# Performance work log

Hardware: AMD Instinct MI355X
Metric: run time of the kernel (lower is better)

## Reference

```python
"""Hybrid decoder trunk: parallel head groups (Hymba-style) of stick-breaking attention and differential attention.

Each layer is one pre-RMSNorm mixer sub-layer. A single combined input projection produces the
q/k/v/gate columns of both head groups. The stick-breaking group has no positional encoding. The
differential group uses partial rotary on the first quarter of each q/k head dim. Each group's
output is multiplied by its own SiLU gate path, the groups are concatenated and passed through one
output projection, then added to the residual. A per-layer input embedding p[i] is then projected to
D_MODEL, gated by a sigmoid of the normalised residual, and added. A final RMSNorm closes the trunk.

Inputs:  x (BATCH, SEQ, D_MODEL) f32, p (DEPTH, BATCH, SEQ, 256) f32, plus weights.
Output:  (BATCH, SEQ, D_MODEL).
"""
import math
import jax, jax.numpy as jnp
from jax import lax
import numpy as np

D_MODEL = 2048
BATCH = 8
SEQ = 2048
DEPTH = 1

D_MIX = D_MODEL
SB_HEADS = 8
SB_HEAD_DIM = 128
SB_WIDTH = SB_HEADS * SB_HEAD_DIM
DF_HEADS = 8
DF_QK_DIM = 64
DF_V_DIM = 2 * DF_QK_DIM
DF_WIDTH = DF_HEADS * DF_V_DIM
ROPE_DIM = DF_QK_DIM // 4
ROPE_THETA = 500000.0
PLE_DIM = 256
Q_BLOCK = 128
NORM_EPS = 1e-6
SUBLN_EPS = 1e-5
LAMBDA_STD = 0.1
IN_SIZES = (SB_WIDTH, SB_WIDTH, SB_WIDTH, SB_WIDTH,
            DF_HEADS * 2 * DF_QK_DIM, DF_HEADS * 2 * DF_QK_DIM,
            DF_WIDTH, DF_WIDTH)
IN_COLS = sum(IN_SIZES)


def rmsnorm(x, g, eps=NORM_EPS):
    xf = x.astype(jnp.float32)
    y = xf * lax.rsqrt(jnp.mean(xf * xf, axis=-1, keepdims=True) + eps)
    return (y * g.astype(jnp.float32)).astype(x.dtype)


def partial_rope(x, pos):
    half = ROPE_DIM // 2
    inv_freq = ROPE_THETA ** (-jnp.arange(0, ROPE_DIM, 2, dtype=jnp.float32) / ROPE_DIM)
    ang = pos.astype(jnp.float32)[:, None] * inv_freq[None, :]
    cos = jnp.cos(ang)[:, None, None, :].astype(x.dtype)
    sin = jnp.sin(ang)[:, None, None, :].astype(x.dtype)
    x1 = x[..., :half]
    x2 = x[..., half:ROPE_DIM]
    rot = jnp.concatenate([x1 * cos - x2 * sin, x2 * cos + x1 * sin], axis=-1)
    return jnp.concatenate([rot, x[..., ROPE_DIM:]], axis=-1)


def stick_breaking_attention(q, k, v):
    """q, k, v: (B, S, H, D). A[t,s] = beta_ts * prod_{s<j<t}(1-beta_tj), s<t only."""
    B, S, H, Dh = q.shape
    nb = S // Q_BLOCK
    scale = Dh ** -0.5
    kpos = jnp.arange(S)
    qb = q.reshape(B, nb, Q_BLOCK, H, Dh).transpose(1, 0, 2, 3, 4)

    def block(args):
        qi, bi = args
        z = jnp.einsum('bqhd,bkhd->bhqk', qi, k).astype(jnp.float32) * scale
        qpos = bi * Q_BLOCK + jnp.arange(Q_BLOCK)
        mask = kpos[None, :] < qpos[:, None]
        log_not_beta = jnp.where(mask, -jax.nn.softplus(z), 0.0)
        later = lax.cumsum(log_not_beta, axis=3, reverse=True) - log_not_beta
        w = jnp.where(mask, jnp.exp(jax.nn.log_sigmoid(z) + later), 0.0)
        return jnp.einsum('bhqk,bkhd->bqhd', w.astype(v.dtype), v)

    out = lax.map(block, (qb, jnp.arange(nb)))
    return out.transpose(1, 0, 2, 3, 4).reshape(B, S, H, Dh)


def differential_attention(q, k, v, lam):
    """q, k: (B, S, H, 2, dq); v: (B, S, H, dv). (softmax1 - lam*softmax2) @ v, causal."""
    B, S, H, _, dq = q.shape
    nb = S // Q_BLOCK
    scale = dq ** -0.5
    kpos = jnp.arange(S)
    qb = q.reshape(B, nb, Q_BLOCK, H, 2, dq).transpose(1, 0, 2, 3, 4, 5)

    def block(args):
        qi, bi = args
        s = jnp.einsum('bqhcd,bkhcd->bhcqk', qi, k).astype(jnp.float32) * scale
        qpos = bi * Q_BLOCK + jnp.arange(Q_BLOCK)
        mask = kpos[None, :] <= qpos[:, None]
        pr = jax.nn.softmax(jnp.where(mask, s, -jnp.inf), axis=-1)
        a = pr[:, :, 0] - lam * pr[:, :, 1]
        return jnp.einsum('bhqk,bkhd->bqhd', a.astype(v.dtype), v)

    out = lax.map(block, (qb, jnp.arange(nb)))
    return out.transpose(1, 0, 2, 3, 4).reshape(B, S, H, v.shape[-1])


def setup_inputs(seed: int = 0) -> dict:
    key = jax.random.key(seed)
    ks = jax.random.split(key, 16)
    f32 = jnp.float32
    nrm = lambda k, shape, scale: jax.random.normal(k, shape, f32) * scale
    return {
        "x": nrm(ks[0], (BATCH, SEQ, D_MODEL), 1.0),
        "p": nrm(ks[1], (DEPTH, BATCH, SEQ, PLE_DIM), 1.0),
        "norm_mix_g": 1.0 + nrm(ks[2], (DEPTH, D_MODEL), 0.02),
        "w_in": nrm(ks[3], (DEPTH, D_MODEL, IN_COLS), D_MODEL ** -0.5),
        "lambda_q1": nrm(ks[4], (DEPTH, DF_QK_DIM), LAMBDA_STD),
        "lambda_k1": nrm(ks[5], (DEPTH, DF_QK_DIM), LAMBDA_STD),
        "lambda_q2": nrm(ks[6], (DEPTH, DF_QK_DIM), LAMBDA_STD),
        "lambda_k2": nrm(ks[7], (DEPTH, DF_QK_DIM), LAMBDA_STD),
        "subln_g": 1.0 + nrm(ks[8], (DEPTH, DF_V_DIM), 0.02),
        "w_out": nrm(ks[9], (DEPTH, D_MIX, D_MODEL), D_MIX ** -0.5),
        "norm_ple_g": 1.0 + nrm(ks[10], (DEPTH, D_MODEL), 0.02),
        "w_ple_gate": nrm(ks[11], (DEPTH, D_MODEL, D_MODEL), D_MODEL ** -0.5),
        "w_ple_proj": nrm(ks[12], (DEPTH, PLE_DIM, D_MODEL), PLE_DIM ** -0.5),
        "norm_final_g": 1.0 + nrm(ks[13], (D_MODEL,), 0.02),
    }


def reference(x, p, norm_mix_g, w_in, lambda_q1, lambda_k1, lambda_q2, lambda_k2, subln_g,
              w_out, norm_ple_g, w_ple_gate, w_ple_proj, norm_final_g):
    B, S, _ = x.shape
    pos = jnp.arange(S)
    split_at = [int(v) for v in np.cumsum(IN_SIZES)[:-1]]
    h = x
    for i in range(DEPTH):
        lambda_init = 0.8 - 0.6 * math.exp(-0.3 * i)
        hn = rmsnorm(h, norm_mix_g[i])
        proj = hn @ w_in[i]
        sb_q, sb_k, sb_v, sb_g, df_q, df_k, df_v, df_g = jnp.split(proj, split_at, axis=-1)

        sb_shape = (B, S, SB_HEADS, SB_HEAD_DIM)
        sb_out = stick_breaking_attention(sb_q.reshape(sb_shape), sb_k.reshape(sb_shape),
                                          sb_v.reshape(sb_shape)).reshape(B, S, SB_WIDTH)

        qk_shape = (B, S, DF_HEADS, 2, DF_QK_DIM)
        dq = partial_rope(df_q.reshape(qk_shape), pos)
        dk = partial_rope(df_k.reshape(qk_shape), pos)
        lam = (jnp.exp(jnp.sum(lambda_q1[i] * lambda_k1[i]).astype(jnp.float32))
               - jnp.exp(jnp.sum(lambda_q2[i] * lambda_k2[i]).astype(jnp.float32))
               + lambda_init)
        df_out = differential_attention(dq, dk, df_v.reshape(B, S, DF_HEADS, DF_V_DIM), lam)
        df_out = rmsnorm(df_out, subln_g[i], SUBLN_EPS) * (1.0 - lambda_init)
        df_out = df_out.reshape(B, S, DF_WIDTH)

        mixed = jnp.concatenate([sb_out * jax.nn.silu(sb_g), df_out * jax.nn.silu(df_g)], axis=-1)
        h = h + mixed @ w_out[i]

        gate = jax.nn.sigmoid(rmsnorm(h, norm_ple_g[i]) @ w_ple_gate[i])
        h = h + gate * (p[i] @ w_ple_proj[i])
    return rmsnorm(h, norm_final_g)
```

## Files before the change

### kernel.hip

```cpp
#include <hip/hip_runtime.h>
#include <hip/hip_cooperative_groups.h>
#include <cstdio>
#include <cstdint>
namespace cg = cooperative_groups;
#ifndef PROBE_DUP
#define PROBE_DUP 0
#endif
namespace pg8 {
#define PG8_LAS __attribute__((address_space(3)))
typedef unsigned short bf16_t;
typedef short bf16x8 __attribute__((ext_vector_type(8)));
typedef float f32x4 __attribute__((ext_vector_type(4)));
typedef unsigned u32x4 __attribute__((ext_vector_type(4)));
constexpr int BM = 256, BK = 64, HALF = 128, HTB = HALF * BK * 2  , STAGE_BYTES = 8 * HTB, NXCD = 8, WGM = 8;

__host__ __device__ __forceinline__ int lds_byte(int r, int c) { const int st = (r >> 4) * 2 + (c >> 5), rr = r & 15, cc = c & 31, ob = rr * 64 + cc * 2; return st * 1024 + (ob ^ (((ob >> 9) & 1) << 5)); }
__host__ __device__ __forceinline__ void stage_rc(int b, int& R, int& C) { const int st = b / 1024, sb = b % 1024, swz = sb ^ (((sb >> 9) & 1) << 5); R = (st >> 1) * 16 + swz / 64; C = (st & 1) * 32 + (swz % 64) / 2; }
__host__ __device__ __forceinline__ int perm32(int rho) { const int n = rho >> 4, i = rho & 15; return 8 * (i >> 2) + 4 * n + (i & 3); }

struct Unit { int pm, pn; };
struct Gemm { const bf16_t* A; const bf16_t* Bt; int M, N, K; };

struct StaticOrder {
    int nM, nN, nwg, G, c;
    __host__ __device__ void init(int M, int N, int G_, int c_) { nM = M / BM; nN = N / BM; nwg = nM * nN; G = G_; c = c_; }
    __host__ __device__ bool next(int i, Unit& u) const {
        const long L = (long)i * G + c; if (L >= nwg) return false;
        int wgid = (int)L; { const int q = nwg / NXCD, r = nwg % NXCD, xcd = wgid % NXCD, off = wgid / NXCD; wgid = (xcd < r ? xcd * (q + 1) : r * (q + 1) + (xcd - r) * q) + off; }
        const int nig = WGM * nN, gid = wgid / nig, fm = gid * WGM, gsz = (nM - fm) < WGM ? (nM - fm) : WGM;
        u.pm = fm + ((wgid % nig) % gsz); u.pn = (wgid % nig) / gsz; return true;
    }
    __device__ __forceinline__ void a_ready(const Unit&) const {}
    __device__ __forceinline__ void done(const Unit&) const {}
};

__device__ __forceinline__ unsigned cvt_pk_bf16(float lo, float hi) { unsigned r; asm volatile("v_cvt_pk_bf16_f32 %0, %1, %2" : "=v"(r) : "v"(lo), "v"(hi)); return r; }
typedef float f32x2 __attribute__((ext_vector_type(2)));
template <class Epi, class Sched, bool ALIGN_EPI = false, bool SP2 = false>
__device__ __forceinline__ void gemm_phase(PG8_LAS unsigned char* lds, const Gemm g, const Sched& S, const Epi& E) {
    const int tid = threadIdx.x, wid = __builtin_amdgcn_readfirstlane(tid >> 6), lane = tid & 63, wr = wid >> 2, wc = wid & 3, fr = lane & 15, fq = lane >> 4;
    const int K = g.K, nt = K / BK;
    unsigned voffA[2], voffB[2];
#pragma unroll
    for (int i = 0; i < 2; ++i) { int R, C; stage_rc(tid * 16 + i * 8192, R, C); const int Rb = Epi::PERM ? ((R & ~31) + perm32(R & 31)) : R;
        voffA[i] = (unsigned)(R * K + C) * 2u; voffB[i] = (unsigned)(Rb * K + C) * 2u; }
    const size_t kstep = (size_t)(BK * 2);
    const size_t hstep = (size_t)HALF * K * 2;
    const size_t tstep = 2 * hstep;
    const unsigned ldsw = (unsigned)wid * 1024u;
    const int aoff = lds_byte(wr * 64 + fr, fq * 8), boff = lds_byte(wc * 32 + fr, fq * 8);
#define PG8_SA(b, h) (((b) * 2 + (h)) * HTB)
#define PG8_SB(b, h) ((4 + (b) * 2 + (h)) * HTB)
#define PG8_STAGE(bufoff, gbase, voff) do { _Pragma("unroll") for (int _i = 0; _i < 2; ++_i) \
        __builtin_amdgcn_global_load_lds((const unsigned*)((const char*)(gbase) + (voff)[_i]), (PG8_LAS unsigned*)(lds + (bufoff) + ldsw + _i * 8192), 16, 0, 0); } while (0)
#define PG8_LDA(dst, b, h) do { _Pragma("unroll") for (int m = 0; m < 4; ++m) _Pragma("unroll") for (int k = 0; k < 2; ++k) dst[m][k] = *(const PG8_LAS bf16x8*)(lds + PG8_SA(b, h) + aoff + m * 2048 + k * 1024); } while (0)
#define PG8_LDB(dst, b, h) do { _Pragma("unroll") for (int n = 0; n < 2; ++n) _Pragma("unroll") for (int k = 0; k < 2; ++k) dst[n][k] = *(const PG8_LAS bf16x8*)(lds + PG8_SB(b, h) + boff + n * 2048 + k * 1024); } while (0)
#define PG8_MMA(ai, bj, At, Bt) do { __builtin_amdgcn_s_setprio(1); _Pragma("unroll") for (int m = 0; m < 4; ++m) _Pragma("unroll") for (int n = 0; n < 2; ++n) _Pragma("unroll") for (int k = 0; k < 2; ++k) \
        acc[ai][bj][m][n] = __builtin_amdgcn_mfma_f32_16x16x32_bf16(Bt[n][k], At[m][k], acc[ai][bj][m][n], 0, 0, 0); __builtin_amdgcn_s_setprio(0); } while (0)
#define PG8_WAIT_V(n) asm volatile("s_waitcnt vmcnt(" #n ")" ::: "memory")
#define PG8_WAIT_L(n) asm volatile("s_waitcnt lgkmcnt(" #n ")" ::: "memory")
#define PG8_BAR __builtin_amdgcn_s_barrier()
#define PG8_SCHED __builtin_amdgcn_sched_barrier(0)
    Unit cur, nxt; int ui = 0;
// ... 93 lines not shown
#define LAS __attribute__((address_space(3)))
typedef unsigned short bf16_t;
typedef short bf16x8 __attribute__((ext_vector_type(8)));
typedef float f32x4 __attribute__((ext_vector_type(4)));
typedef float f32x2 __attribute__((ext_vector_type(2)));
typedef float f32x16 __attribute__((ext_vector_type(16)));
typedef unsigned u32x4 __attribute__((ext_vector_type(4)));
typedef unsigned u32x2 __attribute__((ext_vector_type(2)));

constexpr int NTOK = 16384, DM = 2048, SEQ = 2048, NBATCH = 8, PLE = 256;
constexpr int NPROJ = 6144;
constexpr int PQ_SB = 0, PK_SB = 1024, PG_SB = 2048, PQ_DF = 3072, PK_DF = 4096, PG_DF = 5120;
constexpr float LOG2E = 1.4426950408889634f;
constexpr float SBQ_SCALE = 0.08838834764831845f * LOG2E;
constexpr float DFQ_SCALE = 0.125f * LOG2E;
constexpr float NORM_EPS = 1e-6f, SUBLN_EPS = 1e-5f;
constexpr float LAMBDA_INIT = 0.2f;

constexpr size_t MiB = 1u << 20;
constexpr size_t WS_CTL = 0;
constexpr size_t CTL_SS2 = 0, CTL_SS3 = 65536, CTL_LAM = 131072, CTL_ROPE = 262144;
constexpr size_t WS_WIN = 2 * MiB, WS_WOUT = 34 * MiB, WS_WGATE = 42 * MiB, WS_WPROJ = 50 * MiB, WS_PB = 52 * MiB;
constexpr size_t WS_XN = 64 * MiB, WS_MIXED = 64 * MiB;
constexpr size_t WS_PROJ = 128 * MiB, WS_VT = 320 * MiB, WS_END = 384 * MiB;
constexpr size_t WS_HB = 128 * MiB, WS_PLE = 192 * MiB;
constexpr size_t WS_H2B = 64 * MiB;

constexpr int LDS_BYTES = 131072 + 1024;

__device__ __forceinline__ unsigned cvt_pk(float lo, float hi) { unsigned r; asm volatile("v_cvt_pk_bf16_f32 %0, %1, %2" : "=v"(r) : "v"(lo), "v"(hi)); return r; }
__device__ __forceinline__ float bf_lo(unsigned w) { return __uint_as_float(w << 16); }
__device__ __forceinline__ float bf_hi(unsigned w) { return __uint_as_float(w & 0xffff0000u); }
__device__ __forceinline__ float wave_sum(float v) {
#pragma unroll
    for (int o = 1; o < 64; o <<= 1) v += __shfl_xor(v, o);
    return v;
}
__device__ __forceinline__ float fast_exp2(float x) { return __builtin_amdgcn_exp2f(x); }
__device__ __forceinline__ float fast_log2(float x) { return __builtin_amdgcn_logf(x); }
__device__ __forceinline__ float silu_f(float x) { return x * __builtin_amdgcn_rcpf(1.f + fast_exp2(-x * LOG2E)); }
__device__ __forceinline__ float sigmoid_f(float x) { return __builtin_amdgcn_rcpf(1.f + fast_exp2(-x * LOG2E)); }

namespace pg8 {
struct EpiBf16 {
    static constexpr bool PERM = true, AFTER_DRAIN = false;
    bf16_t* O; int ldc;
    __device__ __forceinline__ void operator()(const f32x4 (&acc)[2][2][4][2], const Unit& u, int wr, int wc, int fr, int fq) const {
        const int row0 = u.pm * BM + wr * 64 + fr; const int col0 = u.pn * BM + wc * 32 + 8 * fq;
#pragma unroll
        for (int ai = 0; ai < 2; ++ai)
#pragma unroll
            for (int m = 0; m < 4; ++m) { bf16_t* rowp = O + (size_t)(row0 + ai * HALF + m * 16) * ldc + col0;
#pragma unroll
                for (int bj = 0; bj < 2; ++bj) { const f32x4 v0 = acc[ai][bj][m][0], v1 = acc[ai][bj][m][1];
                    u32x4 w; w.x = cvt_pk_bf16(v0[0], v0[1]); w.y = cvt_pk_bf16(v0[2], v0[3]); w.z = cvt_pk_bf16(v1[0], v1[1]); w.w = cvt_pk_bf16(v1[2], v1[3]);
                    *(u32x4*)(rowp + bj * HALF) = w; } }
    }
};
struct EpiProj {
    static constexpr bool PERM = true, AFTER_DRAIN = false;
    bf16_t* O; const float* rope;
    __device__ __forceinline__ void operator()(const f32x4 (&acc)[2][2][4][2], const Unit& u, int wr, int wc, int fr, int fq) const {
        const int row0 = u.pm * BM + wr * 64 + fr; const int col0 = u.pn * BM + wc * 32 + 8 * fq;
        const int kind = u.pn >> 2;
        const bool dorope = (kind == 3 || kind == 4) && ((wc & 1) == 0) && (fq < 2);
        const float sc = kind == 0 ? SBQ_SCALE : (kind == 3 ? DFQ_SCALE : 1.f);
        const bool dosilu = (kind == 2 || kind == 5);
#pragma unroll
        for (int ai = 0; ai < 2; ++ai)
#pragma unroll
            for (int m = 0; m < 4; ++m) { const int row = row0 + ai * HALF + m * 16; bf16_t* rowp = O + (size_t)row * NPROJ + col0;
                f32x4 cs0 = {1.f, 0.f, 1.f, 0.f}, cs1 = {1.f, 0.f, 1.f, 0.f};
                if (dorope) { const f32x4* rp = (const f32x4*)(rope + ((size_t)(row & (SEQ - 1)) * 8 + 4 * fq) * 2); cs0 = rp[0]; cs1 = rp[1]; }
#pragma unroll
                for (int bj = 0; bj < 2; ++bj) { f32x4 v0 = acc[ai][bj][m][0], v1 = acc[ai][bj][m][1];
                    if (dorope) {
                        f32x4 a, b;
                        a[0] = v0[0] * cs0[0] - v0[1] * cs0[1]; a[1] = v0[1] * cs0[0] + v0[0] * cs0[1];
                        a[2] = v0[2] * cs0[2] - v0[3] * cs0[3]; a[3] = v0[3] * cs0[2] + v0[2] * cs0[3];
                        b[0] = v1[0] * cs1[0] - v1[1] * cs1[1]; b[1] = v1[1] * cs1[0] + v1[0] * cs1[1];
                        b[2] = v1[2] * cs1[2] - v1[3] * cs1[3]; b[3] = v1[3] * cs1[2] + v1[2] * cs1[3];
                        v0 = a; v1 = b; }
                    if (dosilu) {
#pragma unroll
                        for (int j = 0; j < 4; ++j) { v0[j] = silu_f(v0[j]); v1[j] = silu_f(v1[j]); } }
                    v0 = v0 * sc; v1 = v1 * sc;
                    u32x4 w; w.x = cvt_pk_bf16(v0[0], v0[1]); w.y = cvt_pk_bf16(v0[2], v0[3]); w.z = cvt_pk_bf16(v1[0], v1[1]); w.w = cvt_pk_bf16(v1[2], v1[3]);
                    *(u32x4*)(rowp + bj * HALF) = w; } }
    }
};
struct EpiRes {
    static constexpr bool PERM = false, AFTER_DRAIN = false;
    const float* x; bf16_t* hb; float* ss;
    __device__ __forceinline__ void operator()(const f32x4 (&acc)[2][2][4][2], const Unit& u, int wr, int wc, int fr, int fq) const {
        const int row0 = u.pm * BM + wr * 64 + fr; const int col0 = u.pn * BM + wc * 32 + 4 * fq;
#pragma unroll
        for (int ai = 0; ai < 2; ++ai)
#pragma unroll
            for (int m = 0; m < 4; ++m) { const int row = row0 + ai * HALF + m * 16; const size_t off = (size_t)row * DM + col0; float q = 0.f;
#pragma unroll
                for (int bj = 0; bj < 2; ++bj)
#pragma unroll
                    for (int n = 0; n < 2; ++n) { const size_t o2 = off + bj * HALF + n * 16; const f32x4 hv = *(const f32x4*)(x + o2) + acc[ai][bj][m][n];
                        u32x2 w; w.x = cvt_pk_bf16(hv[0], hv[1]); w.y = cvt_pk_bf16(hv[2], hv[3]); *(u32x2*)(hb + o2) = w;
                        q += (hv[0] * hv[0] + hv[1] * hv[1]) + (hv[2] * hv[2] + hv[3] * hv[3]); }
                q += __shfl_xor(q, 16); q += __shfl_xor(q, 32);
                if (fq == 0) atomicAdd(ss + row, q); }
    }
};
struct EpiGate {
    static constexpr bool PERM = false, AFTER_DRAIN = false;
// ... 5 lines not shown
#pragma unroll
            for (int m = 0; m < 4; ++m) { const int row = row0 + ai * HALF + m * 16; const size_t off = (size_t)row * DM + col0; float q = 0.f;
                const float rstd = rsqrtf(ss2[row] * (1.f / DM) + NORM_EPS);
#pragma unroll
                for (int bj = 0; bj < 2; ++bj)
#pragma unroll
                    for (int n = 0; n < 2; ++n) { const size_t o2 = off + bj * HALF + n * 16; const u32x2 hw = *(const u32x2*)(hb + o2); const f32x4 hv = {bf_lo(hw.x), bf_hi(hw.x), bf_lo(hw.y), bf_hi(hw.y)}; const u32x2 pw = *(const u32x2*)(ple + o2);
                        const f32x4 a = acc[ai][bj][m][n] * rstd; f32x4 h2;
                        h2[0] = hv[0] + sigmoid_f(a[0]) * bf_lo(pw.x); h2[1] = hv[1] + sigmoid_f(a[1]) * bf_hi(pw.x);
                        h2[2] = hv[2] + sigmoid_f(a[2]) * bf_lo(pw.y); h2[3] = hv[3] + sigmoid_f(a[3]) * bf_hi(pw.y);
                        u32x2 w2; w2.x = cvt_pk_bf16(h2[0], h2[1]); w2.y = cvt_pk_bf16(h2[2], h2[3]); *(u32x2*)(h2b + o2) = w2;
                        q += (h2[0] * h2[0] + h2[1] * h2[1]) + (h2[2] * h2[2] + h2[3] * h2[3]); }
                q += __shfl_xor(q, 16); q += __shfl_xor(q, 32);
                if (fq == 0) atomicAdd(ss3 + row, q); }
    }
};
}
namespace att {
constexpr int KP = 272, VP = 144, KT_BYTES = 64 * KP, VT_BYTES = 128 * VP, BUF_BYTES = KT_BYTES + VT_BYTES;
constexpr int FLAG_OFF = 2 * BUF_BYTES;
constexpr int XP = 132;
constexpr float R_DONE = 152.0f;

template <int MODE>
__device__ __forceinline__ void attn_unit(LAS unsigned char* lds, const bf16_t* __restrict__ PROJ, const bf16_t* __restrict__ VT, bf16_t* __restrict__ MIXED,
                                          int b, int hh, int qblk, float lam, const float* __restrict__ subln_g) {
    constexpr int QB = MODE == 0 ? 256 : 128;
    constexpr int NKS = MODE == 0 ? 8 : 4;
    const int tid = threadIdx.x, lane = tid & 63, r = lane & 31, h = lane >> 5;
    const int wid = __builtin_amdgcn_readfirstlane(tid >> 6);
    const int qg = MODE == 0 ? wid : (wid & 3), role = MODE == 0 ? 0 : (wid >> 2);
    const int Q0 = qblk * QB, q0w = Q0 + 32 * qg, tq = q0w + r;
    const size_t tokbase = (size_t)b * SEQ;
    const bf16_t* Kg = PROJ + tokbase * NPROJ + (MODE == 0 ? PK_SB : PK_DF) + hh * 128;
    const bf16_t* Vg = VT + (size_t)((MODE == 0 ? 0 : 1024) + hh * 128) * NTOK + tokbase;
    bf16x8 qf[NKS];
    { const bf16_t* qp = PROJ + (tokbase + tq) * NPROJ + (MODE == 0 ? PQ_SB + hh * 128 : PQ_DF + hh * 128 + role * 64) + 8 * h;
#pragma unroll
      for (int ks = 0; ks < NKS; ++ks) qf[ks] = *(const bf16x8*)(qp + 16 * ks); }
    f32x16 o[4];
#pragma unroll
    for (int d = 0; d < 4; ++d)
#pragma unroll
        for (int i = 0; i < 16; ++i) o[d][i] = 0.f;
    float R = 0.f, m_run = -1e30f, l_run = 0.f;
    const int kr0 = tid >> 4, kc = tid & 15, vr0 = tid >> 3, vc = tid & 7;
    const int vpos0 = 16 * (vc >> 1) + ((vc & 1) ? 4 : 0), vpos1 = 16 * (vc >> 1) + ((vc & 1) ? 12 : 8);
    const int kst = kr0 * KP + kc * 16, vst0 = KT_BYTES + vr0 * VP + vpos0 * 2, vst1 = KT_BYTES + vr0 * VP + vpos1 * 2;
    const bf16_t* kgl = Kg + (size_t)kr0 * NPROJ + kc * 8;
    const bf16_t* vgl = Vg + (size_t)vr0 * NTOK + vc * 8;
    u32x4 kreg[2], vreg[2];
#define ATT_LOAD(t) do { _Pragma("unroll") for (int i_ = 0; i_ < 2; ++i_) { \
        kreg[i_] = *(const u32x4*)(kgl + (size_t)((t) * 64 + 32 * i_) * NPROJ); \
        vreg[i_] = *(const u32x4*)(vgl + (size_t)(64 * i_) * NTOK + (t) * 64); } } while (0)
#define ATT_STORE(bo) do { _Pragma("unroll") for (int i_ = 0; i_ < 2; ++i_) { \
        *(LAS u32x4*)(lds + (bo) + kst + i_ * 32 * KP) = kreg[i_]; \
        *(LAS u32x2*)(lds + (bo) + vst0 + i_ * 64 * VP) = (u32x2){vreg[i_].x, vreg[i_].y}; \
        *(LAS u32x2*)(lds + (bo) + vst1 + i_ * 64 * VP) = (u32x2){vreg[i_].z, vreg[i_].w}; } } while (0)
    const int tl = (Q0 + QB - 1) >> 6;
    const int kfrag = r * KP + (role * 64 + 8 * h) * 2;
    const int vfrag = KT_BYTES + r * VP + (8 * h) * 2;
    volatile LAS int* flags = (volatile LAS int*)(lds + FLAG_OFF);
    __syncthreads();
    ATT_LOAD(tl); ATT_STORE(0);
    __syncthreads();
    int cur = 0, it = 0;
    bool wdone = false;
    for (int t = tl;; --t, ++it) {
        if (t > 0) ATT_LOAD(t - 1);
        const int k0 = 64 * t;
        const bool active = (MODE == 0) ? (!wdone && k0 <= q0w + 30) : (k0 <= q0w + 31);
        if (active) {
            const int bo = cur * BUF_BYTES;
            f32x16 s[2];
#pragma unroll
            for (int kb = 0; kb < 2; ++kb) {
#pragma unroll
                for (int i = 0; i < 16; ++i) s[kb][i] = 0.f;
#pragma unroll
                for (int ks = 0; ks < NKS; ++ks) {
                    const bf16x8 a = *(const LAS bf16x8*)(lds + bo + kfrag + kb * 32 * KP + ks * 32);
                    s[kb] = __builtin_amdgcn_mfma_f32_32x32x16_bf16(a, qf[ks], s[kb], 0, 0, 0);
                }
            }
            bf16x8 pf[2][2];
            if (MODE == 0) {
#pragma unroll
                for (int kbi = 0; kbi < 2; ++kbi) {
                    const int kb = 1 - kbi;
                    const int kbase = k0 + 32 * kb + 4 * h;
                    float c[16]; bool ok[16];
#pragma unroll
                    for (int i = 0; i < 16; ++i) {
                        const int key = kbase + 8 * (i >> 2) + (i & 3);
                        ok[i] = key < tq;
                        const float z = s[kb][i];
                        const float spv = fmaxf(z, 0.f) + fast_log2(1.f + fast_exp2(-fabsf(z)));
                        c[i] = ok[i] ? spv : 0.f;
                    }
                    float T[4], OT[4], pr[4], suf[4];
#pragma unroll
                    for (int g = 0; g < 4; ++g) { c[4 * g + 2] += c[4 * g + 3]; c[4 * g + 1] += c[4 * g + 2]; c[4 * g] += c[4 * g + 1]; T[g] = c[4 * g]; }
#pragma unroll
                    for (int g = 0; g < 4; ++g) { OT[g] = __shfl_xor(T[g], 32); pr[g] = T[g] + OT[g]; }
                    suf[3] = 0.f; suf[2] = pr[3]; suf[1] = suf[2] + pr[2]; suf[0] = suf[1] + pr[1];
                    float w[16];
#pragma unroll
                    for (int g = 0; g < 4; ++g) { const float off = R + suf[g] + (h == 0 ? OT[g] : 0.f);
#pragma unroll
                        for (int j = 0; j < 4; ++j) { const int i = 4 * g + j; const float e = fast_exp2(s[kb][i] - (off + c[i])); w[i] = ok[i] ? e : 0.f; } }
                    R += suf[0] + pr[0];
#pragma unroll
                    for (int sp = 0; sp < 2; ++sp) { u32x4 p; p.x = cvt_pk(w[8 * sp], w[8 * sp + 1]); p.y = cvt_pk(w[8 * sp + 2], w[8 * sp + 3]); p.z = cvt_pk(w[8 * sp + 4], w[8 * sp + 5]); p.w = cvt_pk(w[8 * sp + 6], w[8 * sp + 7]);
                        pf[kb][sp] = __builtin_bit_cast(bf16x8, p); }
                }
                wdone = __all(R >= R_DONE);
            } else {
                float mx = -1e30f;
#pragma unroll
                for (int kb = 0; kb < 2; ++kb) { const int kbase = k0 + 32 * kb + 4 * h;
#pragma unroll
                    for (int i = 0; i < 16; ++i) { const int key = kbase + 8 * (i >> 2) + (i & 3); const float v = (key <= tq) ? s[kb][i] : -1e30f; s[kb][i] = v; mx = fmaxf(mx, v); } }
                mx = fmaxf(mx, __shfl_xor(mx, 32));
                const float m_new = fmaxf(m_run, mx), alpha = fast_exp2(m_run - m_new);
                m_run = m_new;
                float ls = 0.f;
#pragma unroll
                for (int kb = 0; kb < 2; ++kb) {
#pragma unroll
                    for (int i = 0; i < 16; ++i) { const float p = fast_exp2(s[kb][i] - m_new); s[kb][i] = p; ls += p; }
#pragma unroll
                    for (int sp = 0; sp < 2; ++sp) { u32x4 p; p.x = cvt_pk(s[kb][8 * sp], s[kb][8 * sp + 1]); p.y = cvt_pk(s[kb][8 * sp + 2], s[kb][8 * sp + 3]); p.z = cvt_pk(s[kb][8 * sp + 4], s[kb][8 * sp + 5]); p.w = cvt_pk(s[kb][8 * sp + 6], s[kb][8 * sp + 7]);
                        pf[kb][sp] = __builtin_bit_cast(bf16x8, p); }
                }
                l_run = l_run * alpha + ls;
#pragma unroll
                for (int d = 0; d < 4; ++d)
#pragma unroll
                    for (int i = 0; i < 16; ++i) o[d][i] *= alpha;
            }
#pragma unroll
            for (int d = 0; d < 4; ++d)
#pragma unroll
                for (int kb = 0; kb < 2; ++kb)
#pragma unroll
                    for (int sp = 0; sp < 2; ++sp) {
                        const bf16x8 a = *(const LAS bf16x8*)(lds + bo + vfrag + d * 32 * VP + (32 * kb + 16 * sp) * 2);
                        o[d] = __builtin_amdgcn_mfma_f32_32x32x16_bf16(a, pf[kb][sp], o[d], 0, 0, 0);
                    }
        }
        if (t > 0) ATT_STORE((cur ^ 1) * BUF_BYTES);
        if (MODE == 0) { if (lane == 0) flags[(it & 1) * 8 + wid] = wdone ? 1 : 0; }
        __syncthreads();
        if (t == 0) break;
        if (MODE == 0) { int alld = 1;
#pragma unroll
            for (int w2 = 0; w2 < 8; ++w2) alld &= flags[(it & 1) * 8 + w2];
            if (alld) break; }
        cur ^= 1;
    }
#undef ATT_LOAD
#undef ATT_STORE
    const size_t tok = tokbase + tq;
    if (MODE == 0) {
        const bf16_t* gp = PROJ + tok * NPROJ + PG_SB + hh * 128 + 4 * h;
        bf16_t* op = MIXED + tok * DM + hh * 128 + 4 * h;
#pragma unroll
        for (int d = 0; d < 4; ++d)
#pragma unroll
            for (int g = 0; g < 4; ++g) { const u32x2 gw = *(const u32x2*)(gp + 32 * d + 8 * g);
// ... 58 lines not shown
__device__ __forceinline__ void rms_row_to_bf16(const float* __restrict__ xrow, const float* __restrict__ g, bf16_t* __restrict__ orow, int lane) {
    const f32x4* xr = (const f32x4*)xrow + lane; f32x4 v[8]; float s = 0.f;
#pragma unroll
    for (int j = 0; j < 8; ++j) { v[j] = xr[64 * j]; s += (v[j][0] * v[j][0] + v[j][1] * v[j][1]) + (v[j][2] * v[j][2] + v[j][3] * v[j][3]); }
    const float rstd = rsqrtf(wave_sum(s) * (1.f / DM) + NORM_EPS);
    const f32x4* gr = (const f32x4*)g + lane; u32x2* o8 = (u32x2*)orow + lane;
#pragma unroll
    for (int j = 0; j < 8; ++j) { const f32x4 gv = gr[64 * j]; u32x2 w; w.x = cvt_pk(v[j][0] * rstd * gv[0], v[j][1] * rstd * gv[1]); w.y = cvt_pk(v[j][2] * rstd * gv[2], v[j][3] * rstd * gv[3]); o8[64 * j] = w; }
}

struct Args { const float* in[14]; float* out; unsigned char* ws; };

__global__ void __launch_bounds__(512, 2) fwd_megakernel(Args a) {
    extern __shared__ __attribute__((aligned(16))) unsigned char lds_raw[];
    LAS unsigned char* lds = (LAS unsigned char*)lds_raw;
    cg::grid_group grid = cg::this_grid();
    const int tid = threadIdx.x, lane = tid & 63, wave = __builtin_amdgcn_readfirstlane(tid >> 6);
    const int G = gridDim.x, bx = blockIdx.x;
    const int vcu = (G % 8 == 0) ? (bx % 8) * (G / 8) + bx / 8 : bx;
    unsigned char* ws = a.ws;
    float* ss2 = (float*)(ws + WS_CTL + CTL_SS2); float* ss3 = (float*)(ws + WS_CTL + CTL_SS3); float* lamp = (float*)(ws + WS_CTL + CTL_LAM); float* rope = (float*)(ws + WS_CTL + CTL_ROPE);
    bf16_t* WIN = (bf16_t*)(ws + WS_WIN); bf16_t* WOUT = (bf16_t*)(ws + WS_WOUT); bf16_t* WGATE = (bf16_t*)(ws + WS_WGATE); bf16_t* WPROJ = (bf16_t*)(ws + WS_WPROJ);
    bf16_t* PB = (bf16_t*)(ws + WS_PB); bf16_t* XN = (bf16_t*)(ws + WS_XN); bf16_t* MIXED = (bf16_t*)(ws + WS_MIXED); bf16_t* PROJ = (bf16_t*)(ws + WS_PROJ);
    bf16_t* VT = (bf16_t*)(ws + WS_VT); bf16_t* HB = (bf16_t*)(ws + WS_HB); bf16_t* PLEB = (bf16_t*)(ws + WS_PLE); bf16_t* H2B = (bf16_t*)(ws + WS_H2B);
    const float* x = a.in[0]; float* out = a.out;

    for (int rep_ = 0; rep_ < ((PROBE_DUP & 1) ? 2 : 1); ++rep_) {
        if (rep_) __syncthreads();
        const int gw = bx * 8 + wave, NGW = G * 8; const int gt = bx * 512 + tid, NGT = G * 512;
        for (int i = gt; i < 2 * NTOK; i += NGT) ss2[i] = 0.f;
        if (gt == 0) { float s1 = 0.f, s2 = 0.f; for (int i = 0; i < 64; ++i) { s1 += a.in[4][i] * a.in[5][i]; s2 += a.in[6][i] * a.in[7][i]; } lamp[0] = expf(s1) - expf(s2) + LAMBDA_INIT; }
        for (int i = gt; i < SEQ * 8; i += NGT) { const int pos = i >> 3, f = i & 7;
            const float invf = (float)exp2(-(double)f * 0.125 * 18.931568569324174);
            const float angf = (float)pos * invf;
            const double tw = 6.283185307179586476925; double ang = (double)angf; ang -= tw * rint(ang / tw);
            rope[2 * i] = (float)cos(ang); rope[2 * i + 1] = (float)sin(ang); }
        LAS float* scr = (LAS float*)(lds + wave * 16384);
        constexpr int I_IN = (DM / 64) * (8192 / 32), I_SQ = (DM / 64) * (DM / 32), I_PR = (PLE / 64) * (DM / 32);
        for (int it = gw; it < I_IN + 2 * I_SQ + I_PR; it += NGW) {
            int rr = it;
            if (rr < I_IN) { p0_transpose_item<true>(a.in[3], DM, 8192, WIN, nullptr, scr, rr, lane); continue; } rr -= I_IN;
            if (rr < I_SQ) { p0_transpose_item<false>(a.in[9], DM, DM, WOUT, nullptr, scr, rr, lane); continue; } rr -= I_SQ;
            if (rr < I_SQ) { p0_transpose_item<false>(a.in[11], DM, DM, WGATE, a.in[10], scr, rr, lane); continue; } rr -= I_SQ;
            p0_transpose_item<false>(a.in[12], PLE, DM, WPROJ, nullptr, scr, rr, lane);
        }
        for (int m = gw; m < NTOK; m += NGW) rms_row_to_bf16(x + (size_t)m * DM, a.in[2], XN + (size_t)m * DM, lane);
        for (int i = gt; i < NTOK * PLE / 8; i += NGT) { const f32x4 v0 = ((const f32x4*)a.in[1])[2 * i], v1 = ((const f32x4*)a.in[1])[2 * i + 1];
            u32x4 w; w.x = cvt_pk(v0[0], v0[1]); w.y = cvt_pk(v0[2], v0[3]); w.z = cvt_pk(v1[0], v1[1]); w.w = cvt_pk(v1[2], v1[3]); ((u32x4*)PB)[i] = w; }
    }
    grid.sync();
    for (int rep_ = 0; rep_ < ((PROBE_DUP & 2) ? 2 : 1); ++rep_) {
        if (rep_) __syncthreads();
        { pg8::Gemm g{XN, WIN, NTOK, NPROJ, DM}; pg8::StaticOrder S; S.init(NTOK, NPROJ, G, bx); pg8::EpiProj E{PROJ, rope};
          pg8::gemm_phase<pg8::EpiProj, pg8::StaticOrder, true, true>(lds, g, S, E); }
        __syncthreads();
        { pg8::Gemm g{WIN + (size_t)NPROJ * DM, XN, 2048, NTOK, DM}; pg8::StaticOrder S; S.init(2048, NTOK, G, bx); pg8::EpiBf16 E{VT, NTOK};
          pg8::gemm_phase<pg8::EpiBf16, pg8::StaticOrder, true, true>(lds, g, S, E); }
    }
    grid.sync();
    for (int rep_ = 0; rep_ < ((PROBE_DUP & 4) ? 2 : 1); ++rep_) {
        const float lam = lamp[0];
        for (int su = vcu; su < 256; su += G) {
            const int bh = su >> 2, s = su & 3;
#pragma unroll 1
            for (int k = 0; k < 4; ++k) { const int qb = (k == 0) ? s : (k == 1) ? 7 - s : (k == 2) ? 8 + s : 15 - s;
                att::attn_unit<1>(lds, PROJ, VT, MIXED, bh >> 3, bh & 7, qb, lam, a.in[8]); }
        }
#pragma unroll 1
        for (int u = vcu; u < 512; u += G) att::attn_unit<0>(lds, PROJ, VT, MIXED, (u >> 3) >> 3, (u >> 3) & 7, u & 7, lam, a.in[8]);
    }
    grid.sync();
    {
        __syncthreads();
        { pg8::Gemm g{MIXED, WOUT, NTOK, DM, DM}; pg8::StaticOrder S; S.init(NTOK, DM, G, bx); pg8::EpiRes E{x, HB, ss2};
          pg8::gemm_phase<pg8::EpiRes, pg8::StaticOrder, true, true>(lds, g, S, E); }
        __syncthreads();
        { pg8::Gemm g{PB, WPROJ, NTOK, DM, PLE}; pg8::StaticOrder S; S.init(NTOK, DM, G, bx); pg8::EpiBf16 E{PLEB, DM};
          pg8::gemm_phase<pg8::EpiBf16, pg8::StaticOrder, true, true>(lds, g, S, E); }
    }
    grid.sync();
    {
        pg8::Gemm g{HB, WGATE, NTOK, DM, DM}; pg8::StaticOrder S; S.init(NTOK, DM, G, bx); pg8::EpiGate E{HB, H2B, PLEB, ss2, ss3};
        pg8::gemm_phase<pg8::EpiGate, pg8::StaticOrder, true, true>(lds, g, S, E);
    }
    grid.sync();
    {
        const int gw = bx * 8 + wave, NGW = G * 8; const f32x4* gr = (const f32x4*)a.in[13];
        for (int m = gw; m < NTOK; m += NGW) { const float rstd = rsqrtf(ss3[m] * (1.f / DM) + NORM_EPS); f32x4* orow = (f32x4*)(out + (size_t)m * DM); const u32x4* hrow = (const u32x4*)(H2B + (size_t)m * DM);
#pragma unroll
            for (int j = 0; j < 4; ++j) { const int c = lane + 64 * j; const u32x4 hw = hrow[c]; const f32x4 g0 = gr[2 * c], g1 = gr[2 * c + 1];
                orow[2 * c] = (f32x4){bf_lo(hw.x) * rstd * g0[0], bf_hi(hw.x) * rstd * g0[1], bf_lo(hw.y) * rstd * g0[2], bf_hi(hw.y) * rstd * g0[3]};
                orow[2 * c + 1] = (f32x4){bf_lo(hw.z) * rstd * g1[0], bf_hi(hw.z) * rstd * g1[1], bf_lo(hw.w) * rstd * g1[2], bf_hi(hw.w) * rstd * g1[3]}; } }
    }
}

extern "C" void kernel_launch(void* const* d_in, const int* in_sizes, int n_in, void* d_out, int out_size, void* d_ws, size_t ws_size, hipStream_t stream) {
    static int grid = 0;
    if (grid == 0) {
        if (n_in != 14 || out_size != NTOK * DM || ws_size < WS_END) { fprintf(stderr, "kernel_launch: unexpected shapes (n_in %d out %d ws %zu)\n", n_in, out_size, ws_size); grid = -1; return; }
        int dev = 0, cus = 0, per_cu = 0;
        (void)hipGetDevice(&dev); (void)hipDeviceGetAttribute(&cus, hipDeviceAttributeMultiprocessorCount, dev);
        (void)hipFuncSetAttribute((const void*)fwd_megakernel, hipFuncAttributeMaxDynamicSharedMemorySize, LDS_BYTES);
        (void)hipOccupancyMaxActiveBlocksPerMultiprocessor(&per_cu, (const void*)fwd_megakernel, 512, LDS_BYTES);
        if (per_cu < 1) { fprintf(stderr, "kernel_launch: occupancy query says %d blocks/CU\n", per_cu); per_cu = 1; }
        grid = cus * per_cu;
    }
    if (grid < 0) return;
    Args a{};
    for (int i = 0; i < 14; ++i) a.in[i] = (const float*)d_in[i];
// ... 6 lines not shown
```

Before: 1.295 ms.

## Write K and V in attention-tile-contiguous images and restructure attention scheduling

The projection epilogue now also writes the K columns of both head groups into a per-(group,batch,head) contiguous K image. The V-transpose GEMM gets a new epilogue that writes V pre-tiled in 64-token blocks. Attention tiles can then be loaded with fully contiguous 16-byte reads and single LDS stores, replacing strided gathers. The differential attention path also prefetches K and V fragments into registers with sched barriers, skips masking on fully unmasked blocks, and skips rescaling when alpha is 1. The work split changes to pair query blocks across heads, and the stick-breaking step is factored into a helper. This adds a 64 MiB workspace region and extra register pressure.

```diff
diff --git a/kernel.hip b/kernel.hip
--- a/kernel.hip
+++ b/kernel.hip
@@ -3,6 +3,7 @@
 #include <cstdio>
 #include <cstdint>
 namespace cg = cooperative_groups;
+__device__ __forceinline__ int opaque_tid() { int t = (int)threadIdx.x; asm volatile("" : "+v"(t)); return t; }
 #ifndef PROBE_DUP
 #define PROBE_DUP 0
 #endif
@@ -38,7 +39,7 @@
 typedef float f32x2 __attribute__((ext_vector_type(2)));
 template <class Epi, class Sched, bool ALIGN_EPI = false, bool SP2 = false>
 __device__ __forceinline__ void gemm_phase(PG8_LAS unsigned char* lds, const Gemm g, const Sched& S, const Epi& E) {
-    const int tid = threadIdx.x, wid = __builtin_amdgcn_readfirstlane(tid >> 6), lane = tid & 63, wr = wid >> 2, wc = wid & 3, fr = lane & 15, fq = lane >> 4;
+    const int tid = opaque_tid(), wid = __builtin_amdgcn_readfirstlane(tid >> 6), lane = tid & 63, wr = wid >> 2, wc = wid & 3, fr = lane & 15, fq = lane >> 4;
     const int K = g.K, nt = K / BK;
     unsigned voffA[2], voffB[2];
 #pragma unroll
@@ -178,7 +179,7 @@
 constexpr size_t CTL_SS2 = 0, CTL_SS3 = 65536, CTL_LAM = 131072, CTL_ROPE = 262144;
 constexpr size_t WS_WIN = 2 * MiB, WS_WOUT = 34 * MiB, WS_WGATE = 42 * MiB, WS_WPROJ = 50 * MiB, WS_PB = 52 * MiB;
 constexpr size_t WS_XN = 64 * MiB, WS_MIXED = 64 * MiB;
-constexpr size_t WS_PROJ = 128 * MiB, WS_VT = 320 * MiB, WS_END = 384 * MiB;
+constexpr size_t WS_PROJ = 128 * MiB, WS_VT = 320 * MiB, WS_KIMG = 384 * MiB, WS_END = 448 * MiB;
 constexpr size_t WS_HB = 128 * MiB, WS_PLE = 192 * MiB;
 constexpr size_t WS_H2B = 64 * MiB;
 
@@ -215,7 +216,7 @@
 };
 struct EpiProj {
     static constexpr bool PERM = true, AFTER_DRAIN = false;
-    bf16_t* O; const float* rope;
+    bf16_t* O; const float* rope; bf16_t* KI;
     __device__ __forceinline__ void operator()(const f32x4 (&acc)[2][2][4][2], const Unit& u, int wr, int wc, int fr, int fq) const {
         const int row0 = u.pm * BM + wr * 64 + fr; const int col0 = u.pn * BM + wc * 32 + 8 * fq;
         const int kind = u.pn >> 2;
@@ -226,6 +227,8 @@
         for (int ai = 0; ai < 2; ++ai)
 #pragma unroll
             for (int m = 0; m < 4; ++m) { const int row = row0 + ai * HALF + m * 16; bf16_t* rowp = O + (size_t)row * NPROJ + col0;
+                if (kind == 1 || kind == 4) {
+                    const int cw = col0 & 1023; rowp = KI + ((size_t)(((kind == 4 ? 8 : 0) + (row >> 11)) * 8 + (cw >> 7)) * SEQ + (row & (SEQ - 1))) * 128 + (cw & 127); }
                 f32x4 cs0 = {1.f, 0.f, 1.f, 0.f}, cs1 = {1.f, 0.f, 1.f, 0.f};
                 if (dorope) { const f32x4* rp = (const f32x4*)(rope + ((size_t)(row & (SEQ - 1)) * 8 + 4 * fq) * 2); cs0 = rp[0]; cs1 = rp[1]; }
 #pragma unroll
@@ -242,7 +245,25 @@
                         for (int j = 0; j < 4; ++j) { v0[j] = silu_f(v0[j]); v1[j] = silu_f(v1[j]); } }
                     v0 = v0 * sc; v1 = v1 * sc;
                     u32x4 w; w.x = cvt_pk_bf16(v0[0], v0[1]); w.y = cvt_pk_bf16(v0[2], v0[3]); w.z = cvt_pk_bf16(v1[0], v1[1]); w.w = cvt_pk_bf16(v1[2], v1[3]);
-                    *(u32x4*)(rowp + bj * HALF) = w; } }
+                    *(u32x4*)(rowp + ((kind == 1 || kind == 4) ? bj * SEQ * 128 : bj * HALF)) = w; } }
+    }
+};
+struct EpiVt {
+    static constexpr bool PERM = true, AFTER_DRAIN = false;
+    bf16_t* O;
+    __device__ __forceinline__ void operator()(const f32x4 (&acc)[2][2][4][2], const Unit& u, int wr, int wc, int fr, int fq) const {
+        const int row0 = u.pm * BM + wr * 64 + fr; const int col0 = u.pn * BM + wc * 32 + 8 * fq;
+        const int p0 = (fq & 1) ? 4 : 0, p1 = (fq & 1) ? 12 : 8;
+#pragma unroll
+        for (int ai = 0; ai < 2; ++ai)
+#pragma unroll
+            for (int m = 0; m < 4; ++m) { const int row = row0 + ai * HALF + m * 16; const int gh = row >> 7, d = row & 127;
+#pragma unroll
+                for (int bj = 0; bj < 2; ++bj) { const int col = col0 + bj * HALF; const int b = col >> 11, sq = col & (SEQ - 1);
+                    bf16_t* tp = O + ((size_t)((((gh >> 3) * 8 + b) * 8 + (gh & 7)) * 32 + (sq >> 6)) * 128 + d) * 64 + (sq & 48);
+                    const f32x4 v0 = acc[ai][bj][m][0], v1 = acc[ai][bj][m][1];
+                    u32x2 w0, w1; w0.x = cvt_pk_bf16(v0[0], v0[1]); w0.y = cvt_pk_bf16(v0[2], v0[3]); w1.x = cvt_pk_bf16(v1[0], v1[1]); w1.y = cvt_pk_bf16(v1[2], v1[3]);
+                    *(u32x2*)(tp + p0) = w0; *(u32x2*)(tp + p1) = w1; } }
     }
 };
 struct EpiRes {
@@ -294,18 +315,45 @@
 constexpr int XP = 132;
 constexpr float R_DONE = 152.0f;
 
+template <bool MASK>
+__device__ __forceinline__ void sb_block(const f32x16& sv, int kbase, int tq, int h, float& R, bf16x8 (&pf)[2]) {
+    float c[16];
+#pragma unroll
+    for (int i = 0; i < 16; ++i) {
+        const float z = sv[i];
+        const float spv = fmaxf(z, 0.f) + fast_log2(1.f + fast_exp2(-fabsf(z)));
+        c[i] = (!MASK || (kbase + 8 * (i >> 2) + (i & 3) < tq)) ? spv : 0.f;
+    }
+    float T[4], OT[4], pr[4], suf[4];
+#pragma unroll
+    for (int g = 0; g < 4; ++g) { c[4 * g + 2] += c[4 * g + 3]; c[4 * g + 1] += c[4 * g + 2]; c[4 * g] += c[4 * g + 1]; T[g] = c[4 * g]; }
+#pragma unroll
+    for (int g = 0; g < 4; ++g) { OT[g] = __shfl_xor(T[g], 32); pr[g] = T[g] + OT[g]; }
+    suf[3] = 0.f; suf[2] = pr[3]; suf[1] = suf[2] + pr[2]; suf[0] = suf[1] + pr[1];
+    float w[16];
+#pragma unroll
+    for (int g = 0; g < 4; ++g) { const float off = R + suf[g] + (h == 0 ? OT[g] : 0.f);
+#pragma unroll
+        for (int j = 0; j < 4; ++j) { const int i = 4 * g + j; const float e = fast_exp2(sv[i] - (off + c[i])); w[i] = (!MASK || (kbase + 8 * (i >> 2) + (i & 3) < tq)) ? e : 0.f; } }
+    R += suf[0] + pr[0];
+#pragma unroll
+    for (int sp = 0; sp < 2; ++sp) { u32x4 p; p.x = cvt_pk(w[8 * sp], w[8 * sp + 1]); p.y = cvt_pk(w[8 * sp + 2], w[8 * sp + 3]); p.z = cvt_pk(w[8 * sp + 4], w[8 * sp + 5]); p.w = cvt_pk(w[8 * sp + 6], w[8 * sp + 7]);
+        pf[sp] = __builtin_bit_cast(bf16x8, p); }
+}
+
 template <int MODE>
-__device__ __forceinline__ void attn_unit(LAS unsigned char* lds, const bf16_t* __restrict__ PROJ, const bf16_t* __restrict__ VT, bf16_t* __restrict__ MIXED,
+__device__ __forceinline__ void attn_unit(LAS unsigned char* lds, const bf16_t* __restrict__ PROJ, const bf16_t* __restrict__ KIMG, const bf16_t* __restrict__ VT, bf16_t* __restrict__ MIXED,
                                           int b, int hh, int qblk, float lam, const float* __restrict__ subln_g) {
     constexpr int QB = MODE == 0 ? 256 : 128;
     constexpr int NKS = MODE == 0 ? 8 : 4;
-    const int tid = threadIdx.x, lane = tid & 63, r = lane & 31, h = lane >> 5;
+    const int tid = opaque_tid(), lane = tid & 63, r = lane & 31, h = lane >> 5;
     const int wid = __builtin_amdgcn_readfirstlane(tid >> 6);
     const int qg = MODE == 0 ? wid : (wid & 3), role = MODE == 0 ? 0 : (wid >> 2);
     const int Q0 = qblk * QB, q0w = Q0 + 32 * qg, tq = q0w + r;
     const size_t tokbase = (size_t)b * SEQ;
-    const bf16_t* Kg = PROJ + tokbase * NPROJ + (MODE == 0 ? PK_SB : PK_DF) + hh * 128;
-    const bf16_t* Vg = VT + (size_t)((MODE == 0 ? 0 : 1024) + hh * 128) * NTOK + tokbase;
+    const int gbh = ((MODE == 0 ? 0 : 8) + b) * 8 + hh;
+    const bf16_t* Kg = KIMG + (size_t)gbh * SEQ * 128;
+    const bf16_t* Vg = VT + (size_t)gbh * 32 * 8192;
     bf16x8 qf[NKS];
     { const bf16_t* qp = PROJ + (tokbase + tq) * NPROJ + (MODE == 0 ? PQ_SB + hh * 128 : PQ_DF + hh * 128 + role * 64) + 8 * h;
 #pragma unroll
@@ -317,18 +365,16 @@
         for (int i = 0; i < 16; ++i) o[d][i] = 0.f;
     float R = 0.f, m_run = -1e30f, l_run = 0.f;
     const int kr0 = tid >> 4, kc = tid & 15, vr0 = tid >> 3, vc = tid & 7;
-    const int vpos0 = 16 * (vc >> 1) + ((vc & 1) ? 4 : 0), vpos1 = 16 * (vc >> 1) + ((vc & 1) ? 12 : 8);
-    const int kst = kr0 * KP + kc * 16, vst0 = KT_BYTES + vr0 * VP + vpos0 * 2, vst1 = KT_BYTES + vr0 * VP + vpos1 * 2;
-    const bf16_t* kgl = Kg + (size_t)kr0 * NPROJ + kc * 8;
-    const bf16_t* vgl = Vg + (size_t)vr0 * NTOK + vc * 8;
+    const int kst = kr0 * KP + kc * 16, vst = KT_BYTES + vr0 * VP + vc * 16;
+    const bf16_t* kgl = Kg + tid * 8;
+    const bf16_t* vgl = Vg + tid * 8;
     u32x4 kreg[2], vreg[2];
 #define ATT_LOAD(t) do { _Pragma("unroll") for (int i_ = 0; i_ < 2; ++i_) { \
-        kreg[i_] = *(const u32x4*)(kgl + (size_t)((t) * 64 + 32 * i_) * NPROJ); \
-        vreg[i_] = *(const u32x4*)(vgl + (size_t)(64 * i_) * NTOK + (t) * 64); } } while (0)
+        kreg[i_] = *(const u32x4*)(kgl + (size_t)(t) * 8192 + i_ * 4096); \
+        vreg[i_] = *(const u32x4*)(vgl + (size_t)(t) * 8192 + i_ * 4096); } } while (0)
 #define ATT_STORE(bo) do { _Pragma("unroll") for (int i_ = 0; i_ < 2; ++i_) { \
         *(LAS u32x4*)(lds + (bo) + kst + i_ * 32 * KP) = kreg[i_]; \
-        *(LAS u32x2*)(lds + (bo) + vst0 + i_ * 64 * VP) = (u32x2){vreg[i_].x, vreg[i_].y}; \
-        *(LAS u32x2*)(lds + (bo) + vst1 + i_ * 64 * VP) = (u32x2){vreg[i_].z, vreg[i_].w}; } } while (0)
+        *(LAS u32x4*)(lds + (bo) + vst + i_ * 64 * VP) = vreg[i_]; } } while (0)
     const int tl = (Q0 + QB - 1) >> 6;
     const int kfrag = r * KP + (role * 64 + 8 * h) * 2;
     const int vfrag = KT_BYTES + r * VP + (8 * h) * 2;
@@ -345,54 +391,58 @@
         if (active) {
             const int bo = cur * BUF_BYTES;
             f32x16 s[2];
-#pragma unroll
-            for (int kb = 0; kb < 2; ++kb) {
-#pragma unroll
-                for (int i = 0; i < 16; ++i) s[kb][i] = 0.f;
-#pragma unroll
-                for (int ks = 0; ks < NKS; ++ks) {
-                    const bf16x8 a = *(const LAS bf16x8*)(lds + bo + kfrag + kb * 32 * KP + ks * 32);
-                    s[kb] = __builtin_amdgcn_mfma_f32_32x32x16_bf16(a, qf[ks], s[kb], 0, 0, 0);
+            bf16x8 vf[4][2][2];
+            if (MODE == 1) {
+                bf16x8 kf[2][NKS];
+#pragma unroll
+                for (int kb = 0; kb < 2; ++kb)
+#pragma unroll
+                    for (int ks = 0; ks < NKS; ++ks) kf[kb][ks] = *(const LAS bf16x8*)(lds + bo + kfrag + kb * 32 * KP + ks * 32);
+                __builtin_amdgcn_sched_barrier(0);
+#pragma unroll
+                for (int kb = 0; kb < 2; ++kb) {
+#pragma unroll
+                    for (int i = 0; i < 16; ++i) s[kb][i] = 0.f;
+#pragma unroll
+                    for (int ks = 0; ks < NKS; ++ks) s[kb] = __builtin_amdgcn_mfma_f32_32x32x16_bf16(kf[kb][ks], qf[ks], s[kb], 0, 0, 0);
+                }
+                __builtin_amdgcn_sched_barrier(0);
+#pragma unroll
+                for (int d = 0; d < 2; ++d)
+#pragma unroll
+                    for (int kb = 0; kb < 2; ++kb)
+#pragma unroll
+                        for (int sp = 0; sp < 2; ++sp) vf[d][kb][sp] = *(const LAS bf16x8*)(lds + bo + vfrag + d * 32 * VP + (32 * kb + 16 * sp) * 2);
+                __builtin_amdgcn_sched_barrier(0);
+            } else {
+#pragma unroll
+                for (int kb = 0; kb < 2; ++kb) {
+#pragma unroll
+                    for (int i = 0; i < 16; ++i) s[kb][i] = 0.f;
+#pragma unroll
+                    for (int ks = 0; ks < NKS; ++ks) {
+                        const bf16x8 a = *(const LAS bf16x8*)(lds + bo + kfrag + kb * 32 * KP + ks * 32);
+                        s[kb] = __builtin_amdgcn_mfma_f32_32x32x16_bf16(a, qf[ks], s[kb], 0, 0, 0);
+                    }
                 }
             }
             bf16x8 pf[2][2];
             if (MODE == 0) {
-#pragma unroll
-                for (int kbi = 0; kbi < 2; ++kbi) {
-                    const int kb = 1 - kbi;
-                    const int kbase = k0 + 32 * kb + 4 * h;
-                    float c[16]; bool ok[16];
-#pragma unroll
-                    for (int i = 0; i < 16; ++i) {
-                        const int key = kbase + 8 * (i >> 2) + (i & 3);
-                        ok[i] = key < tq;
-                        const float z = s[kb][i];
-                        const float spv = fmaxf(z, 0.f) + fast_log2(1.f + fast_exp2(-fabsf(z)));
-                        c[i] = ok[i] ? spv : 0.f;
-                    }
-                    float T[4], OT[4], pr[4], suf[4];
-#pragma unroll
-                    for (int g = 0; g < 4; ++g) { c[4 * g + 2] += c[4 * g + 3]; c[4 * g + 1] += c[4 * g + 2]; c[4 * g] += c[4 * g + 1]; T[g] = c[4 * g]; }
-#pragma unroll
-                    for (int g = 0; g < 4; ++g) { OT[g] = __shfl_xor(T[g], 32); pr[g] = T[g] + OT[g]; }
-                    suf[3] = 0.f; suf[2] = pr[3]; suf[1] = suf[2] + pr[2]; suf[0] = suf[1] + pr[1];
-                    float w[16];
-#pragma unroll
-                    for (int g = 0; g < 4; ++g) { const float off = R + suf[g] + (h == 0 ? OT[g] : 0.f);
-#pragma unroll
-                        for (int j = 0; j < 4; ++j) { const int i = 4 * g + j; const float e = fast_exp2(s[kb][i] - (off + c[i])); w[i] = ok[i] ? e : 0.f; } }
-                    R += suf[0] + pr[0];
-#pragma unroll
-                    for (int sp = 0; sp < 2; ++sp) { u32x4 p; p.x = cvt_pk(w[8 * sp], w[8 * sp + 1]); p.y = cvt_pk(w[8 * sp + 2], w[8 * sp + 3]); p.z = cvt_pk(w[8 * sp + 4], w[8 * sp + 5]); p.w = cvt_pk(w[8 * sp + 6], w[8 * sp + 7]);
-                        pf[kb][sp] = __builtin_bit_cast(bf16x8, p); }
-                }
+                { sb_block<true>(s[1], k0 + 32 + 4 * h, tq, h, R, pf[1]); sb_block<true>(s[0], k0 + 4 * h, tq, h, R, pf[0]); }
                 wdone = __all(R >= R_DONE);
             } else {
                 float mx = -1e30f;
-#pragma unroll
-                for (int kb = 0; kb < 2; ++kb) { const int kbase = k0 + 32 * kb + 4 * h;
-#pragma unroll
-                    for (int i = 0; i < 16; ++i) { const int key = kbase + 8 * (i >> 2) + (i & 3); const float v = (key <= tq) ? s[kb][i] : -1e30f; s[kb][i] = v; mx = fmaxf(mx, v); } }
+                if (k0 + 63 > q0w) {
+#pragma unroll
+                    for (int kb = 0; kb < 2; ++kb) { const int kbase = k0 + 32 * kb + 4 * h;
+#pragma unroll
+                        for (int i = 0; i < 16; ++i) { const int key = kbase + 8 * (i >> 2) + (i & 3); const float v = (key <= tq) ? s[kb][i] : -1e30f; s[kb][i] = v; mx = fmaxf(mx, v); } }
+                } else {
+#pragma unroll
+                    for (int kb = 0; kb < 2; ++kb)
+#pragma unroll
+                        for (int i = 0; i < 16; ++i) mx = fmaxf(mx, s[kb][i]);
+                }
                 mx = fmaxf(mx, __shfl_xor(mx, 32));
                 const float m_new = fmaxf(m_run, mx), alpha = fast_exp2(m_run - m_new);
                 m_run = m_new;
@@ -406,18 +456,30 @@
                         pf[kb][sp] = __builtin_bit_cast(bf16x8, p); }
                 }
                 l_run = l_run * alpha + ls;
-#pragma unroll
-                for (int d = 0; d < 4; ++d)
-#pragma unroll
-                    for (int i = 0; i < 16; ++i) o[d][i] *= alpha;
+                if (!__all(alpha == 1.f)) {
+#pragma unroll
+                    for (int d = 0; d < 4; ++d)
+#pragma unroll
+                        for (int i = 0; i < 16; ++i) o[d][i] *= alpha;
+                }
             }
+            if (MODE == 1) {
+                __builtin_amdgcn_sched_barrier(0);
+#pragma unroll
+                for (int d = 2; d < 4; ++d)
+#pragma unroll
+                    for (int kb = 0; kb < 2; ++kb)
+#pragma unroll
+                        for (int sp = 0; sp < 2; ++sp) vf[d][kb][sp] = *(const LAS bf16x8*)(lds + bo + vfrag + d * 32 * VP + (32 * kb + 16 * sp) * 2);
+                __builtin_amdgcn_sched_barrier(0);
+            }
 #pragma unroll
             for (int d = 0; d < 4; ++d)
 #pragma unroll
                 for (int kb = 0; kb < 2; ++kb)
 #pragma unroll
                     for (int sp = 0; sp < 2; ++sp) {
-                        const bf16x8 a = *(const LAS bf16x8*)(lds + bo + vfrag + d * 32 * VP + (32 * kb + 16 * sp) * 2);
+                        const bf16x8 a = (MODE == 1) ? vf[d][kb][sp] : *(const LAS bf16x8*)(lds + bo + vfrag + d * 32 * VP + (32 * kb + 16 * sp) * 2);
                         o[d] = __builtin_amdgcn_mfma_f32_32x32x16_bf16(a, pf[kb][sp], o[d], 0, 0, 0);
                     }
         }
@@ -522,7 +584,7 @@
     float* ss2 = (float*)(ws + WS_CTL + CTL_SS2); float* ss3 = (float*)(ws + WS_CTL + CTL_SS3); float* lamp = (float*)(ws + WS_CTL + CTL_LAM); float* rope = (float*)(ws + WS_CTL + CTL_ROPE);
     bf16_t* WIN = (bf16_t*)(ws + WS_WIN); bf16_t* WOUT = (bf16_t*)(ws + WS_WOUT); bf16_t* WGATE = (bf16_t*)(ws + WS_WGATE); bf16_t* WPROJ = (bf16_t*)(ws + WS_WPROJ);
     bf16_t* PB = (bf16_t*)(ws + WS_PB); bf16_t* XN = (bf16_t*)(ws + WS_XN); bf16_t* MIXED = (bf16_t*)(ws + WS_MIXED); bf16_t* PROJ = (bf16_t*)(ws + WS_PROJ);
-    bf16_t* VT = (bf16_t*)(ws + WS_VT); bf16_t* HB = (bf16_t*)(ws + WS_HB); bf16_t* PLEB = (bf16_t*)(ws + WS_PLE); bf16_t* H2B = (bf16_t*)(ws + WS_H2B);
+    bf16_t* VT = (bf16_t*)(ws + WS_VT); bf16_t* KIMG = (bf16_t*)(ws + WS_KIMG); bf16_t* HB = (bf16_t*)(ws + WS_HB); bf16_t* PLEB = (bf16_t*)(ws + WS_PLE); bf16_t* H2B = (bf16_t*)(ws + WS_H2B);
     const float* x = a.in[0]; float* out = a.out;
 
     for (int rep_ = 0; rep_ < ((PROBE_DUP & 1) ? 2 : 1); ++rep_) {
@@ -551,23 +613,23 @@
     grid.sync();
     for (int rep_ = 0; rep_ < ((PROBE_DUP & 2) ? 2 : 1); ++rep_) {
         if (rep_) __syncthreads();
-        { pg8::Gemm g{XN, WIN, NTOK, NPROJ, DM}; pg8::StaticOrder S; S.init(NTOK, NPROJ, G, bx); pg8::EpiProj E{PROJ, rope};
+        { pg8::Gemm g{XN, WIN, NTOK, NPROJ, DM}; pg8::StaticOrder S; S.init(NTOK, NPROJ, G, bx); pg8::EpiProj E{PROJ, rope, KIMG};
           pg8::gemm_phase<pg8::EpiProj, pg8::StaticOrder, true, true>(lds, g, S, E); }
         __syncthreads();
-        { pg8::Gemm g{WIN + (size_t)NPROJ * DM, XN, 2048, NTOK, DM}; pg8::StaticOrder S; S.init(2048, NTOK, G, bx); pg8::EpiBf16 E{VT, NTOK};
-          pg8::gemm_phase<pg8::EpiBf16, pg8::StaticOrder, true, true>(lds, g, S, E); }
+        { pg8::Gemm g{WIN + (size_t)NPROJ * DM, XN, 2048, NTOK, DM}; pg8::StaticOrder S; S.init(2048, NTOK, G, bx); pg8::EpiVt E{VT};
+          pg8::gemm_phase<pg8::EpiVt, pg8::StaticOrder, true, true>(lds, g, S, E); }
     }
     grid.sync();
     for (int rep_ = 0; rep_ < ((PROBE_DUP & 4) ? 2 : 1); ++rep_) {
         const float lam = lamp[0];
         for (int su = vcu; su < 256; su += G) {
-            const int bh = su >> 2, s = su & 3;
+            const int grp = su >> 4, j = su & 15;
 #pragma unroll 1
-            for (int k = 0; k < 4; ++k) { const int qb = (k == 0) ? s : (k == 1) ? 7 - s : (k == 2) ? 8 + s : 15 - s;
-                att::attn_unit<1>(lds, PROJ, VT, MIXED, bh >> 3, bh & 7, qb, lam, a.in[8]); }
+            for (int k = 0; k < 4; ++k) { const int bh = 4 * grp + k; const int qb = (k & 1) ? 15 - j : j;
+                att::attn_unit<1>(lds, PROJ, KIMG, VT, MIXED, bh >> 3, bh & 7, qb, lam, a.in[8]); }
         }
 #pragma unroll 1
-        for (int u = vcu; u < 512; u += G) att::attn_unit<0>(lds, PROJ, VT, MIXED, (u >> 3) >> 3, (u >> 3) & 7, u & 7, lam, a.in[8]);
+        for (int u = vcu; u < 512; u += G) att::attn_unit<0>(lds, PROJ, KIMG, VT, MIXED, (u >> 3) >> 3, (u >> 3) & 7, u & 7, lam, a.in[8]);
     }
     grid.sync();
     {
@@ -585,6 +647,7 @@
     }
     grid.sync();
     {
+        const int tid5 = opaque_tid(), lane = tid5 & 63, wave = __builtin_amdgcn_readfirstlane(tid5 >> 6);
         const int gw = bx * 8 + wave, NGW = G * 8; const f32x4* gr = (const f32x4*)a.in[13];
         for (int m = gw; m < NTOK; m += NGW) { const float rstd = rsqrtf(ss3[m] * (1.f / DM) + NORM_EPS); f32x4* orow = (f32x4*)(out + (size_t)m * DM); const u32x4* hrow = (const u32x4*)(H2B + (size_t)m * DM);
 #pragma unroll
```

Result: no change. 1.290 ms (-0.4%).
